# Kernel optimization log

Measured on AMD Instinct MI355X. Metric: run time of the kernel, lower is better.

The kernel has to match this reference:

```python
import numpy as np
import jax
import jax.numpy as jnp
from jax import lax

D_MODEL = 1024
BATCH = 32
SEQ = 256
DEPTH = 2
DEC_BATCH = 2
DEC_SEQ = 4096
PAST_LEN = 512

GRID_W = 64
HEAD_DIM = 64
N_BRANCH = 4
BRANCH_W = D_MODEL // N_BRANCH
A_HQ = BRANCH_W // HEAD_DIM
A_HKV = A_HQ // 2
WINDOW = 128
Q_BLOCK = 128
LRU_W = BRANCH_W
LRU_BLOCKS = 4
LRU_BW = LRU_W // LRU_BLOCKS
LRU_C = 8.0
CONV_W = 4
CONV_LEFT = CONV_W // 2
GDN_H = 4
GDN_DK = BRANCH_W // GDN_H
GDN_DV = BRANCH_W // GDN_H
CHUNK = 64
D_HQ = BRANCH_W // HEAD_DIM
D_HKV = D_HQ // 2
D_FF = 4 * D_MODEL
ROPE_BASE = 10000.0
EPS = 1e-6
NEG = -1e30
IN_WIDTHS = (A_HQ * HEAD_DIM, A_HKV * HEAD_DIM, A_HKV * HEAD_DIM,
             LRU_W, LRU_W,
             GDN_H * GDN_DK, GDN_H * GDN_DK, GDN_H * GDN_DV, GDN_H * GDN_DV, 2 * GDN_H, 2 * GDN_H,
             D_HQ * HEAD_DIM, D_HKV * HEAD_DIM, D_HKV * HEAD_DIM)
IN_COLS = sum(IN_WIDTHS)


def split_points():
    return tuple(int(s) for s in np.cumsum(IN_WIDTHS)[:-1])


def rms_norm(x, g):
    xf = x.astype(jnp.float32)
    y = xf * lax.rsqrt(jnp.mean(xf * xf, axis=-1, keepdims=True) + EPS)
    return (y * g.astype(jnp.float32)).astype(x.dtype)


def l2_normalize(x):
    return x * lax.rsqrt(jnp.sum(x * x, axis=-1, keepdims=True) + EPS)


def modulate(x, g, shift, scale):
    return rms_norm(x, g) * (1 + scale[:, None, :]) + shift[:, None, :]


def centred_dwconv(x, w):
    T = x.shape[1]
    xp = jnp.pad(x, ((0, 0), (CONV_LEFT, CONV_W - 1 - CONV_LEFT), (0, 0)))
    return sum(xp[:, j:j + T] * w[j] for j in range(CONV_W))


def axial_rope(T):
    rows = T // GRID_W
    row = jnp.repeat(jnp.arange(rows, dtype=jnp.float32), GRID_W)
    col = jnp.tile(jnp.arange(GRID_W, dtype=jnp.float32), rows)
    n_freq = HEAD_DIM // 4
    inv = ROPE_BASE ** (-jnp.arange(n_freq, dtype=jnp.float32) / n_freq)
    ang = jnp.stack([row[:, None] * inv, col[:, None] * inv], axis=1)
    return jnp.cos(ang), jnp.sin(ang)


def apply_rope(x, cos, sin):
    T = x.shape[1]
    shp = (T,) + (1,) * (x.ndim - 3) + cos.shape[1:]
    c = cos.reshape(shp)
    s = sin.reshape(shp)
    xr = x.astype(jnp.float32).reshape(x.shape[:-1] + (2, 2, HEAD_DIM // 4))
    x1 = xr[..., 0, :]
    x2 = xr[..., 1, :]
    out = jnp.stack([x1 * c - x2 * s, x2 * c + x1 * s], axis=-2)
    return out.reshape(x.shape).astype(x.dtype)


def sink_softmax(s, sink):
    if sink is None:
        return jax.nn.softmax(s, axis=-1)
    sk = sink.astype(jnp.float32)[:, :, None, None]
    m = jnp.maximum(jnp.max(s, axis=-1, keepdims=True), sk)
    e = jnp.exp(s - m)
    return e / (jnp.sum(e, axis=-1, keepdims=True) + jnp.exp(sk - m))


def attn_heads(q, k, v, qg, kg, hq, hkv):
    B, T, _ = q.shape
    q = rms_norm(q.reshape(B, T, hkv, hq // hkv, HEAD_DIM), qg)
    k = rms_norm(k.reshape(B, T, hkv, HEAD_DIM), kg)
    return q, k, v.reshape(B, T, hkv, HEAD_DIM)


def blocked_attention(q, k, v, sink):
    B, T, HKV, G, _ = q.shape
    nb = T // Q_BLOCK
    qb = jnp.moveaxis(q.reshape(B, nb, Q_BLOCK, HKV, G, HEAD_DIM), 1, 0)
    scale = HEAD_DIM ** -0.5

    def one_block(qi):
        s = jnp.einsum("bqhgd,bkhd->bhgqk", qi, k).astype(jnp.float32) * scale
        p = sink_softmax(s, sink).astype(v.dtype)
        return jnp.einsum("bhgqk,bkhd->bqhgd", p, v)

    o = lax.map(one_block, qb)
    return jnp.moveaxis(o, 0, 1).reshape(B, T, HKV * G * HEAD_DIM)


def banded_attention(q, k, v, ck, cv, sink):
    B, T, HKV, G, _ = q.shape
    nb = T // WINDOW
    qb = q.reshape(B, nb, WINDOW, HKV, G, HEAD_DIM)

    def band(t):
        tp = jnp.pad(t, ((0, 0), (WINDOW, WINDOW), (0, 0), (0, 0))).reshape(B, nb + 2, WINDOW, HKV, HEAD_DIM)
        return jnp.concatenate([tp[:, :-2], tp[:, 1:-1], tp[:, 2:]], axis=2)

    kb, vb = band(k), band(v)
    qpos = jnp.arange(nb)[:, None] * WINDOW + jnp.arange(WINDOW)[None]
    kpos = jnp.arange(nb)[:, None] * WINDOW - WINDOW + jnp.arange(3 * WINDOW)[None]
    valid = ((kpos >= 0) & (kpos < T))[:, None, :]
    mask = valid & (jnp.abs(qpos[:, :, None] - kpos[:, None, :]) <= WINDOW)
    scale = HEAD_DIM ** -0.5
    s_loc = jnp.einsum("bnqhgd,bnkhd->bnhgqk", qb, kb).astype(jnp.float32) * scale
    s_loc = jnp.where(mask[None, :, None, None], s_loc, NEG)
    s_ctx = jnp.einsum("bnqhgd,bkhd->bnhgqk", qb, ck).astype(jnp.float32) * scale
    p = sink_softmax(jnp.concatenate([s_ctx, s_loc], axis=-1), sink).astype(v.dtype)
    C = ck.shape[1]
    o = (jnp.einsum("bnhgqk,bkhd->bnqhgd", p[..., :C], cv)
         + jnp.einsum("bnhgqk,bnkhd->bnqhgd", p[..., C:], vb))
    return o.reshape(B, T, HKV * G * HEAD_DIM)


def rglru_direction(x, wr, br, wi, bi, lam, h0):
    B, T, _ = x.shape
    xb = x.reshape(B, T, LRU_BLOCKS, LRU_BW)
    r = jax.nn.sigmoid(jnp.einsum("btnc,ncd->btnd", xb, wr).reshape(B, T, LRU_W) + br)
    i = jax.nn.sigmoid(jnp.einsum("btnc,ncd->btnd", xb, wi).reshape(B, T, LRU_W) + bi)
    log_a = -LRU_C * r * jax.nn.softplus(-lam.astype(jnp.float32))
    a = jnp.exp(log_a)
    b = jnp.sqrt(-jnp.expm1(2.0 * log_a)) * (i * x)
    a_cum, h = lax.associative_scan(lambda e1, e2: (e1[0] * e2[0], e2[0] * e1[1] + e2[1]), (a, b), axis=1)
    h = h + a_cum * h0.astype(jnp.float32)[:, None, :]
    return h, h[:, -1]


def rglru_mixer(xr, gate, lp, st0):
    x = (centred_dwconv(xr, lp["lru_conv_w"]) + lp["lru_conv_b"]).astype(jnp.float32)
    hf, sf = rglru_direction(x, lp["lru_wr"][0], lp["lru_br"][0], lp["lru_wi"][0], lp["lru_bi"][0],
                             lp["lru_lam"][0], st0[:, 0])
    hb, sb = rglru_direction(jnp.flip(x, 1), lp["lru_wr"][1], lp["lru_br"][1], lp["lru_wi"][1],
                             lp["lru_bi"][1], lp["lru_lam"][1], st0[:, 1])
    y = (hf + jnp.flip(hb, 1)) * jax.nn.gelu(gate.astype(jnp.float32))
    return y.astype(xr.dtype), jnp.stack([sf, sb], axis=1)


def gdn_chunked(q, k, v, g, beta, s0):
    B, T, H, DK = q.shape
    DV = v.shape[-1]
    N = T // CHUNK

    def chunks(t):
        return jnp.moveaxis(t.reshape((B, N, CHUNK, H) + t.shape[3:]), 3, 1)

    q, k, v, g, beta = chunks(q), chunks(k), chunks(v), chunks(g), chunks(beta)
    gc = jnp.cumsum(g, axis=-1)
    idx = jnp.arange(CHUNK)
    incl = idx[:, None] >= idx[None, :]
    strict = idx[:, None] > idx[None, :]
    decay = jnp.exp(jnp.where(incl, gc[..., :, None] - gc[..., None, :], -jnp.inf))
    kk = jnp.einsum("bhnid,bhnjd->bhnij", k, k)
    lower = jnp.eye(CHUNK, dtype=jnp.float32) + jnp.where(strict, beta[..., None] * kk * decay, 0.0)
    rhs = jnp.concatenate([v * beta[..., None], k * (beta * jnp.exp(gc))[..., None]], axis=-1)
    sol = lax.linalg.triangular_solve(lower, rhs, left_side=True, lower=True)
    u, w = sol[..., :DV], sol[..., DV:]
    qk = jnp.einsum("bhnid,bhnjd->bhnij", q, k) * decay

    def step(S, xs):
        q_i, k_i, u_i, w_i, qk_i, gc_i = xs
        v_new = u_i - jnp.einsum("bhck,bhkv->bhcv", w_i, S)
        o = (jnp.einsum("bhck,bhkv->bhcv", q_i * jnp.exp(gc_i)[..., None], S)
             + jnp.einsum("bhij,bhjv->bhiv", qk_i, v_new))
        g_last = gc_i[..., -1:]
        S = (S * jnp.exp(g_last)[..., None]
             + jnp.einsum("bhck,bhcv->bhkv", k_i * jnp.exp(g_last - gc_i)[..., None], v_new))
        return S, o

    xs = tuple(jnp.moveaxis(t, 2, 0) for t in (q, k, u, w, qk, gc))
    S, o = lax.scan(step, s0.astype(jnp.float32), xs)
    o = jnp.moveaxis(jnp.moveaxis(o, 0, 2), 1, 3).reshape(B, T, H, DV)
    return o, S


def gdn_mixer(q, k, v, z, a, bb, lp, s0):
    B, T, _ = q.shape
    qkv = jax.nn.silu(centred_dwconv(jnp.concatenate([q, k, v], axis=-1), lp["gdn_conv_w"]).astype(jnp.float32))
    q, k, v = jnp.split(qkv, (GDN_H * GDN_DK, 2 * GDN_H * GDN_DK), axis=-1)
    q = l2_normalize(q.reshape(B, T, GDN_H, GDN_DK)) * (GDN_DK ** -0.5)
    k = l2_normalize(k.reshape(B, T, GDN_H, GDN_DK))
    v = v.reshape(B, T, GDN_H, GDN_DV)
    a = a.astype(jnp.float32).reshape(B, T, 2, GDN_H)
    g = -jnp.exp(lp["gdn_a_log"].astype(jnp.float32)) * jax.nn.softplus(a + lp["gdn_dt_bias"])
    beta = jax.nn.sigmoid(bb.astype(jnp.float32).reshape(B, T, 2, GDN_H))
    of, sf = gdn_chunked(q, k, v, g[:, :, 0], beta[:, :, 0], s0[:, 0])
    fl = lambda t: jnp.flip(t, 1)
    ob, sb = gdn_chunked(fl(q), fl(k), fl(v), fl(g[:, :, 1]), fl(beta[:, :, 1]), s0[:, 1])
    o = rms_norm(of + fl(ob), lp["gdn_norm_g"]) * jax.nn.silu(z.astype(jnp.float32).reshape(B, T, GDN_H, GDN_DV))
    return o.reshape(B, T, BRANCH_W).astype(z.dtype), jnp.stack([sf, sb], axis=1)


def token_mixing(h, lp, ctx, rope):
    B, T, _ = h.shape
    (aq, ak, av, lx, lg, gq, gk, gv, gz, ga, gb, dq, dk, dv) = jnp.split(h @ lp["w_in"], split_points(), axis=-1)
    aq, ak, av = attn_heads(aq, ak, av, lp["a_qn_g"], lp["a_kn_g"], A_HQ, A_HKV)
    dq, dk, dv = attn_heads(dq, dk, dv, lp["d_qn_g"], lp["d_kn_g"], D_HQ, D_HKV)
    sink = lp["a_sink"].reshape(A_HKV, A_HQ // A_HKV)
    if ctx is None:
        o_a = blocked_attention(aq, ak, av, sink)
        o_d = blocked_attention(dq, dk, dv, None)
        lru0 = jnp.zeros((B, 2, LRU_W), jnp.float32)
        gdn0 = jnp.zeros((B, 2, GDN_H, GDN_DK, GDN_DV), jnp.float32)
    else:
# ... rest of the reference not shown
```

## Files before the change

### kernel.hip

```cpp
#include <hip/hip_runtime.h>
#include <hip/hip_cooperative_groups.h>
#include <cstdio>
namespace cg = cooperative_groups;

#ifndef MULTI_LAUNCH
#define MULTI_LAUNCH 0
#endif
#ifndef PHM
#define PHM 0xFFFFFFFFu
#endif
#define PHON(b) ((PHM >> (b)) & 1u)
#ifndef DUPM
#define DUPM 0u
#endif
#define NREP(b) (1 + ((DUPM >> (b)) & 1u))

typedef unsigned short u16;
using bf16x8 = __attribute__((ext_vector_type(8))) short;
using f32x4 = __attribute__((ext_vector_type(4))) float;
using u32x4 = __attribute__((ext_vector_type(4))) unsigned;
#define DI __device__ __forceinline__
#define MFMA16(a, b, c) __builtin_amdgcn_mfma_f32_16x16x32_bf16((a), (b), (c), 0, 0, 0)

constexpr int NTOK = 16384;
// ... 324 lines not shown
      for (int j = 0; j < 4; ++j) { pp[i][j][0] = pack2(acc[i][j][0], acc[i][j][1]); pp[i][j][1] = pack2(acc[i][j][2], acc[i][j][3]); }
    zero_acc<4, 4>(acc);
    gemm_acc<4, 4, true>(acc, H, 1024, WM + (size_t)m * 1024 * 1024, 1024, 1024, smem,
                         m < 3 ? BR + (m + 1) * 256 : nullptr, 1024, WB + (size_t)(m + 1) * 1024 * 256, 256);
    {
      const int tid_ = ltid(), wn_ = (tid_ >> 6) & 1, lq_ = tid_ & 15;
      float bias4[4];
#pragma unroll
      for (int j = 0; j < 4; ++j) bias4[j] = bm[m * 1024 + n0 + wn_ * 64 + j * 16 + lq_];
#pragma unroll
      for (int i = 0; i < 4; ++i) {
#pragma unroll
        for (int j = 0; j < 4; ++j) {
          float v0 = bflo(am[i][j][0]) + sigm(acc[i][j][0] + bias4[j]) * bflo(pp[i][j][0]);
          float v1 = bfhi(am[i][j][0]) + sigm(acc[i][j][1] + bias4[j]) * bfhi(pp[i][j][0]);
          float v2 = bflo(am[i][j][1]) + sigm(acc[i][j][2] + bias4[j]) * bflo(pp[i][j][1]);
          float v3 = bfhi(am[i][j][1]) + sigm(acc[i][j][3] + bias4[j]) * bfhi(pp[i][j][1]);
          am[i][j][0] = pack2(v0, v1); am[i][j][1] = pack2(v2, v3);
          asm volatile("" : "+v"(am[i][j][0]), "+v"(am[i][j][1]));
          __builtin_amdgcn_sched_barrier(0);
        }
      }
    }
  }
  u16* C = (u16*)(p->ws + WS_MERGED);
  EPI_LOOP(4, 4) { int row = EPI_ROW(m0, 4), col = EPI_COL(n0, 4); const unsigned w = am[i][j][r >> 1]; C[(size_t)row * 1024 + col] = (u16)((r & 1) ? (w >> 16) : (w & 0xffffu)); }
}

DI void wout_item(KP p, int l, int mt, int nt, unsigned char* smem) {
  const int m0 = mt * (GMT * 32), n0 = nt * 128;
  f32x4 acc[GMT][4]; zero_acc<GMT, 4>(acc);
  gemm_acc<GMT, 4>(acc, (const u16*)(p->ws + WS_MERGED) + (size_t)m0 * 1024, 1024, (const u16*)(p->ws + WS_WO) + (size_t)n0 * 1024, 1024, 1024, smem);
  const float* g1 = (const float*)(p->ws + WS_MOD) + (l * 3 + mod_group(m0)) * 6144 + 2048;
  EPI_LOOP(GMT, 4) { int row = EPI_ROW(m0, GMT), col = EPI_COL(n0, 4); p->out[(size_t)row * DM + col] = x_in_row(p, l, row)[col] + g1[col] * acc[i][j][r]; }
}

DI void w1_item(KP p, int mt, int nt, unsigned char* smem) {
  const int m0 = mt * (GMT * 32), n0 = nt * 128;
  f32x4 acc[GMT][4]; zero_acc<GMT, 4>(acc);
  gemm_acc<GMT, 4>(acc, (const u16*)(p->ws + WS_H) + (size_t)m0 * 1024, 1024, (const u16*)(p->ws + WS_W1) + (size_t)n0 * 1024, 1024, 1024, smem);
  u16* C = (u16*)(p->ws + WS_HIDDEN);
  EPI_LOOP(GMT, 4) { int row = EPI_ROW(m0, GMT), col = EPI_COL(n0, 4); float v = fmaxf(acc[i][j][r], 0.f); C[(size_t)row * 4096 + col] = f2bf(v * v); }
}

DI void w2_item(KP p, int l, int mt, int nt, unsigned char* smem) {
  const int m0 = mt * (GMT * 32), n0 = nt * 128;
  f32x4 acc[GMT][4]; zero_acc<GMT, 4>(acc);
  gemm_acc<GMT, 4>(acc, (const u16*)(p->ws + WS_HIDDEN) + (size_t)m0 * 4096, 4096, (const u16*)(p->ws + WS_W2) + (size_t)n0 * 4096, 4096, 4096, smem);
  const float* g2 = (const float*)(p->ws + WS_MOD) + (l * 3 + mod_group(m0)) * 6144 + 5120;
  EPI_LOOP(GMT, 4) { int row = EPI_ROW(m0, GMT), col = EPI_COL(n0, 4); float* o = p->out + (size_t)row * DM + col; *o = *o + g2[col] * acc[i][j][r]; }
}

DI void prep_load(const u16* R, int lane, float (&hv)[12], float (&vv4)[4]) {
#pragma unroll
  for (int hh = 0; hh < 12; ++hh) {
    const int col = hh < 4 ? C_AQ + hh * 64 : (hh < 6 ? C_AK + (hh - 4) * 64 : (hh < 10 ? C_DQ + (hh - 6) * 64 : C_DK + (hh - 10) * 64));
    hv[hh] = bf2f(R[col + lane]);
  }
  vv4[0] = bf2f(R[C_AV + lane]); vv4[1] = bf2f(R[C_AV + 64 + lane]); vv4[2] = bf2f(R[C_DV + lane]); vv4[3] = bf2f(R[C_DV + 64 + lane]);
}
DI void prep_token(KP p, int l, int row, int lane, u16* R, const float (&hv)[12], const float (&vv4)[4]) {
  const bool lat = row >= 8192;
  float cs = 1.f, sn = 0.f;
  if (lat) {
    int t = (row - 8192) & 4095;
    int pos = (lane < 32) ? (t >> 6) : (t & 63);
    float inv = __expf(-(float)(lane & 15) * (9.210340371976184f / 16.f));
    float ang = (float)pos * inv;
    cs = __cosf(ang); sn = __sinf(ang);
  }
  const int b = row >> 8, t = row & 255;
#pragma unroll
  for (int hh = 0; hh < 12; ++hh) {
    int col; const float* g;
    if (hh < 4) { col = C_AQ + hh * 64; g = p->in[15] + l * 64; }
    else if (hh < 6) { col = C_AK + (hh - 4) * 64; g = p->in[16] + l * 64; }
    else if (hh < 10) { col = C_DQ + (hh - 6) * 64; g = p->in[29] + l * 64; }
    else { col = C_DK + (hh - 10) * 64; g = p->in[30] + l * 64; }
    float v = hv[hh];
    float ss = wave_sum(v * v);
    float y = v * rsqrtf(ss * (1.f / 64.f) + 1e-6f) * g[lane];
    if (lat) {
      float yp = __shfl_xor(y, 16, 64);
      y = ((lane & 31) < 16) ? (y * cs - yp * sn) : (y * cs + yp * sn);
    } else {
      if (hh == 4 || hh == 5) p->out[O_AK + ((size_t)(b * 2 + l) * 256 + t) * 128 + (hh - 4) * 64 + lane] = y;
      if (hh >= 10) p->out[O_DK + ((size_t)(b * 2 + l) * 256 + t) * 128 + (hh - 10) * 64 + lane] = y;
    }
    R[col + lane] = f2bf(y);
  }
  if (lat) {
    const int bl = (row - 8192) >> 12, tl = (row - 8192) & 4095;
    u16* VT = (u16*)(p->ws + WS_VT) + (size_t)lane * 4608 + 512 + tl;
#pragma unroll
    for (int q = 0; q < 4; ++q)
      VT[(size_t)(((q >> 1) * 2 + bl) * 2 + (q & 1)) * 64 * 4608] = f2bf(vv4[q]);
  }
  if (!lat) {
    size_t o = ((size_t)(b * 2 + l) * 256 + t) * 128;
    p->out[O_AV + o + lane] = vv4[0]; p->out[O_AV + o + 64 + lane] = vv4[1];
    p->out[O_DV + o + lane] = vv4[2]; p->out[O_DV + o + 64 + lane] = vv4[3];
  }
}
DI void prep_item(KP p, int l, int item) {
  const int tid = ltid(), lane = tid & 63, wave = tid >> 6;
  const int row0 = item * 8 + wave * 2;
  u16* R0 = (u16*)(p->ws + WS_INPROJ) + (size_t)row0 * LDI;
  u16* R1 = R0 + LDI;
  float hv0[12], vv0[4], hv1[12], vv1[4];
  prep_load(R0, lane, hv0, vv0); prep_load(R1, lane, hv1, vv1);
  prep_token(p, l, row0, lane, R0, hv0, vv0);
  prep_token(p, l, row0 + 1, lane, R1, hv1, vv1);
}

DI void kvc_item(KP p, int l, int item) {
  u16* KC = (u16*)(p->ws + WS_KC);
#pragma unroll
  for (int it = 0; it < 8; ++it) {
    int idx4 = item * 2048 + it * 256 + ltid();
    int e = idx4 * 4;
    int d = e & 63, key = (e >> 6) & 511, sel = e >> 15;
    int kv = sel & 1, kvh = (sel >> 1) & 1, b = (sel >> 2) & 1, mixer = sel >> 3;
    const float* srcb = mixer ? (kv ? p->in[6] : p->in[5]) : (kv ? p->in[4] : p->in[3]);
    const float* src = srcb + ((size_t)((b * 2 + l) * 512 + key) * 2 + kvh) * 64 + d;
    float4 v = *(const float4*)src;
    *(uint2*)(KC + e) = make_uint2(pack2(v.x, v.y), pack2(v.z, v.w));
    if (kv) {
      u16* VT = (u16*)(p->ws + WS_VT) + ((size_t)((mixer * 2 + b) * 2 + kvh) * 64 + d) * 4608 + key;
      VT[0] = f2bf(v.x); VT[4608] = f2bf(v.y); VT[2 * 4608] = f2bf(v.z); VT[3 * 4608] = f2bf(v.w);
    }
  }
}

DI void attn_item(KP p, int l, int it, unsigned char* smem) {
  u16* sK = (u16*)smem;
  u16* sVt = sK + 64 * 72;
  const int tid = ltid(), lane = tid & 63, wave = tid >> 6, lq = lane & 15, quad = lane >> 4;
  int kind, b, qh, qb;
  if (it < 512) { kind = it >> 8; int r = it & 255; b = r >> 7; qh = (r >> 5) & 3; qb = r & 31; }
  else { int r = it - 512; kind = 2 + (r >> 8); r &= 255; b = r >> 3; qh = (r >> 1) & 3; qb = r & 1; }
  const bool isD = (kind == 0 || kind == 3), lat = kind < 2;
  const int seqrow0 = lat ? 8192 + b * 4096 : b * 256;
  const int q0 = qb * 128, kvh = qh >> 1;
  const int qcol = (isD ? C_DQ : C_AQ) + qh * 64, kcol = (isD ? C_DK : C_AK) + kvh * 64, vcol = (isD ? C_DV : C_AV) + kvh * 64;
  const int ocol = (isD ? 768 : 0) + qh * 64;
  const int ncache = lat ? 8 : 0;
  int kt_lo = 0, kt_hi = lat ? 64 : 4;
  if (kind == 1) { kt_lo = max(0, 2 * qb - 2); kt_hi = min(64, 2 * qb + 4); }
  const int ntiles = ncache + kt_hi - kt_lo;
  const bool band = (kind == 1);
  const u16* INP = (const u16*)(p->ws + WS_INPROJ);
  const u16* KCk = (const u16*)(p->ws + WS_KC) + (size_t)((((isD ? 1 : 0) * 2 + b) * 2 + kvh) * 2) * 512 * 64;
  const u16* KCv = KCk + 512 * 64;
  const float sinkv = isD ? -1e30f : p->in[17][l * 4 + qh];

  bf16x8 qf[2][2];
#pragma unroll
  for (int nt = 0; nt < 2; ++nt)
#pragma unroll
    for (int s = 0; s < 2; ++s) qf[nt][s] = ld8(INP + (size_t)(seqrow0 + q0 + wave * 32 + nt * 16 + lq) * LDI + qcol + s * 32 + quad * 8);
  float mrun[2], lsum[2];
  f32x4 oacc[4][2];
#pragma unroll
  for (int nt = 0; nt < 2; ++nt) { mrun[nt] = sinkv; lsum[nt] = (!isD && quad == 0) ? 1.f : 0.f; }
#pragma unroll
  for (int dt = 0; dt < 4; ++dt)
#pragma unroll
    for (int nt = 0; nt < 2; ++nt) oacc[dt][nt] = f32x4{0.f, 0.f, 0.f, 0.f};

  const int key = tid >> 2, seg = (tid & 3) * 16;
  u32x4 rk[2], rv[2];
  const u16* VTp = (const u16*)(p->ws + WS_VT) + ((size_t)(((isD ? 1 : 0) * 2 + b) * 2 + kvh) * 64 + key) * 4608 + seg;
  auto tile_ptrs = [&](int t, const u16*& kp, const u16*& vp) {
    if (t < ncache) { kp = KCk + (size_t)(t * 64 + key) * 64 + seg; vp = VTp + t * 64; }
    else {
      const u16* rowp = INP + (size_t)(seqrow0 + (kt_lo + t - ncache) * 64 + key) * LDI; kp = rowp + kcol + seg;
      vp = lat ? VTp + 512 + (kt_lo + t - ncache) * 64 : rowp + vcol + seg;
    }
  };
  { const u16 *kp, *vp; tile_ptrs(0, kp, vp); rk[0] = *(const u32x4*)kp; rk[1] = *(const u32x4*)(kp + 8); rv[0] = *(const u32x4*)vp; rv[1] = *(const u32x4*)(vp + 8); }
  for (int t = 0; t < ntiles; ++t) {
    __syncthreads();
    *(u32x4*)(sK + key * 72 + seg) = rk[0]; *(u32x4*)(sK + key * 72 + seg + 8) = rk[1];
    if (lat) {
      *(u32x4*)(sVt + key * 72 + seg) = rv[0]; *(u32x4*)(sVt + key * 72 + seg + 8) = rv[1];
    } else {
      unsigned vv[8] = {rv[0].x, rv[0].y, rv[0].z, rv[0].w, rv[1].x, rv[1].y, rv[1].z, rv[1].w};
#pragma unroll
      for (int e = 0; e < 8; ++e) { sVt[(seg + 2 * e) * 72 + key] = (u16)(vv[e] & 0xffffu); sVt[(seg + 2 * e + 1) * 72 + key] = (u16)(vv[e] >> 16); }
    }
    __syncthreads();
    if (t + 1 < ntiles) { const u16 *kp, *vp; tile_ptrs(t + 1, kp, vp); rk[0] = *(const u32x4*)kp; rk[1] = *(const u32x4*)(kp + 8); rv[0] = *(const u32x4*)vp; rv[1] = *(const u32x4*)(vp + 8); }
    f32x4 sacc[4][2];
#pragma unroll
    for (int mt = 0; mt < 4; ++mt) {
      sacc[mt][0] = f32x4{0.f, 0.f, 0.f, 0.f}; sacc[mt][1] = f32x4{0.f, 0.f, 0.f, 0.f};
#pragma unroll
      for (int s = 0; s < 2; ++s) {
        bf16x8 ka = ld8(sK + (mt * 16 + lq) * 72 + s * 32 + quad * 8);
        sacc[mt][0] = MFMA16(ka, qf[0][s], sacc[mt][0]);
        sacc[mt][1] = MFMA16(ka, qf[1][s], sacc[mt][1]);
      }
    }
    const bool masked_tile = band && t >= ncache;
    const int kbase = (kt_lo + t - ncache) * 64;
    bf16x8 pf[2][2];
#pragma unroll
    for (int nt = 0; nt < 2; ++nt) {
      const int qi = q0 + wave * 32 + nt * 16 + lq;
      float tmax = -1e30f;
#pragma unroll
      for (int mt = 0; mt < 4; ++mt)
#pragma unroll
        for (int r = 0; r < 4; ++r) {
          float s = sacc[mt][nt][r] * 0.125f;
          if (masked_tile) { int kj = kbase + mt * 16 + quad * 4 + r; int dlt = qi - kj; if (dlt > 128 || dlt < -128) s = -1e30f; }
          sacc[mt][nt][r] = s; tmax = fmaxf(tmax, s);
        }
      tmax = fmaxf(tmax, __shfl_xor(tmax, 16, 64)); tmax = fmaxf(tmax, __shfl_xor(tmax, 32, 64));
      const float mnew = fmaxf(mrun[nt], tmax);
      const float alpha = __expf(mrun[nt] - mnew);
      float ps = 0.f;
#pragma unroll
      for (int mt = 0; mt < 4; ++mt)
#pragma unroll
        for (int r = 0; r < 4; ++r) { float e = __expf(sacc[mt][nt][r] - mnew); sacc[mt][nt][r] = e; ps += e; }
      lsum[nt] = lsum[nt] * alpha + ps; mrun[nt] = mnew;
#pragma unroll
      for (int dt = 0; dt < 4; ++dt)
#pragma unroll
        for (int r = 0; r < 4; ++r) oacc[dt][nt][r] *= alpha;
      pf[nt][0] = pack8(sacc[0][nt], sacc[1][nt]);
      pf[nt][1] = pack8(sacc[2][nt], sacc[3][nt]);
    }
#pragma unroll
    for (int dt = 0; dt < 4; ++dt)
#pragma unroll
      for (int s2 = 0; s2 < 2; ++s2) {
        bf16x8 va = ldperm(sVt + (dt * 16 + lq) * 72 + s2 * 32 + quad * 4);
        oacc[dt][0] = MFMA16(va, pf[0][s2], oacc[dt][0]);
        oacc[dt][1] = MFMA16(va, pf[1][s2], oacc[dt][1]);
      }
  }
  u16* BR = (u16*)(p->ws + WS_BRANCH);
#pragma unroll
  for (int nt = 0; nt < 2; ++nt) {
    float lt = lsum[nt]; lt += __shfl_xor(lt, 16, 64); lt += __shfl_xor(lt, 32, 64);
    const float inv = 1.f / lt;
    const size_t row = seqrow0 + q0 + wave * 32 + nt * 16 + lq;
#pragma unroll
    for (int dt = 0; dt < 4; ++dt)
      *(uint2*)(BR + row * 1024 + ocol + dt * 16 + quad * 4) = make_uint2(pack2(oacc[dt][nt][0] * inv, oacc[dt][nt][1] * inv), pack2(oacc[dt][nt][2] * inv, oacc[dt][nt][3] * inv));
  }
  __syncthreads();
}

DI int lru_xoff(int t, int c) { return t * 256 + (c ^ ((t & 7) << 3)); }
template <bool FINAL>
DI void lru_item(KP p, int l, int ci, unsigned char* smem) {
  u16* sxb = (u16*)smem;
  u16* sla = sxb + 32 * 256;
  u16* sbv = sla + 32 * 256;
  u16* shf = sbv + 32 * 256;
  const int tid = ltid(), ch = tid, lane = tid & 63, n = tid >> 6, lq = lane & 15, quad = lane >> 4;
  const int r0 = ci * 32;
  const bool lat = r0 >= 8192;
  int b, T, seqrow0;
  if (!lat) { b = r0 >> 8; T = 256; seqrow0 = b * 256; } else { b = (r0 - 8192) >> 12; T = 4096; seqrow0 = 8192 + b * 4096; }
  const int t0 = r0 - seqrow0;
  const u16* INP = (const u16*)(p->ws + WS_INPROJ);
  __syncthreads();
  {
    const float* cw = p->in[18] + l * 4 * 256;
    const float w0 = cw[ch], w1 = cw[256 + ch], w2 = cw[512 + ch], w3 = cw[768 + ch], cb = p->in[19][l * 256 + ch];
    auto ld = [&](int t) -> float { return (t >= 0 && t < T) ? bf2f(INP[(size_t)(seqrow0 + t) * LDI + C_LX + ch]) : 0.f; };
    float xin[35];
#pragma unroll
    for (int q = 0; q < 35; ++q) xin[q] = ld(t0 - 2 + q);
#pragma unroll
    for (int t = 0; t < 32; ++t) sxb[lru_xoff(t, ch)] = f2bf(xin[t] * w0 + xin[t + 1] * w1 + xin[t + 2] * w2 + xin[t + 3] * w3 + cb);
  }
  __syncthreads();
  const int nch = T / 32, c = t0 / 32;
  float* LC = (float*)(p->ws + WS_LRUC);
  bf16x8 af[2][2];
#pragma unroll
  for (int mt = 0; mt < 2; ++mt)
#pragma unroll
    for (int s2 = 0; s2 < 2; ++s2) af[mt][s2] = ld8(sxb + lru_xoff(mt * 16 + lq, n * 64 + s2 * 32 + quad * 8));
  for (int dir = 0; dir < 2; ++dir) {
    bf16x8 wf[2][4][2];
    {
      const u32x4* WF = (const u32x4*)(p->ws + WS_LRUW);
#pragma unroll
      for (int g = 0; g < 2; ++g)
#pragma unroll
        for (int j = 0; j < 4; ++j)
#pragma unroll
          for (int s2 = 0; s2 < 2; ++s2)
            wf[g][j][s2] = __builtin_bit_cast(bf16x8, WF[(size_t)((((((l * 2 + dir) * 2 + g) * 4 + n) * 4 + j) * 2 + s2)) * 64 + lane]);
    }
#pragma unroll
    for (int j = 0; j < 4; ++j) {
      f32x4 acc[2][2];
#pragma unroll
      for (int g = 0; g < 2; ++g) {
        f32x4 a0 = {0.f, 0.f, 0.f, 0.f}, a1 = {0.f, 0.f, 0.f, 0.f};
#pragma unroll
        for (int s2 = 0; s2 < 2; ++s2) { a0 = MFMA16(af[0][s2], wf[g][j][s2], a0); a1 = MFMA16(af[1][s2], wf[g][j][s2], a1); }
        acc[g][0] = a0; acc[g][1] = a1;
      }
      const int cc = n * 64 + j * 16 + lq;
      const float br = p->in[21][(l * 2 + dir) * 256 + cc], bi = p->in[23][(l * 2 + dir) * 256 + cc];
      const float sp = softplusf_(-p->in[24][(l * 2 + dir) * 256 + cc]);
#pragma unroll
      for (int mt = 0; mt < 2; ++mt)
#pragma unroll
        for (int r = 0; r < 4; ++r) {
          const int t = mt * 16 + quad * 4 + r;
          const float la = -8.f * sigm(acc[0][mt][r] + br) * sp;
          const float xt = bf2f(sxb[lru_xoff(t, cc)]);
          const float bb = sqrtf(-expm1f(2.f * la)) * sigm(acc[1][mt][r] + bi) * xt;
          sla[t * 256 + cc] = f2bf(la); sbv[t * 256 + cc] = f2bf(bb);
        }
    }
    __syncthreads();
    float h = 0.f, lasum = 0.f;
    if (FINAL) {
      h = lat ? p->in[7][((b * 2 + l) * 2 + dir) * 256 + ch] : 0.f;
      const int ncar = dir == 0 ? c : nch - 1 - c;
      const int cstart = dir == 0 ? ci - c : ci - c + nch - 1, cstep = dir == 0 ? 1 : -1;
      for (int q0 = 0; q0 < ncar; q0 += 16) {
        float ca[16], chh[16];
#pragma unroll
        for (int q = 0; q < 16; ++q) {
          const int qq = q0 + q < ncar ? q0 + q : ncar - 1;
          const float* C = LC + ((size_t)((cstart + cstep * qq) * 2 + dir) * 2) * 256;
          ca[q] = C[ch]; chh[q] = C[256 + ch];
        }
#pragma unroll
        for (int q = 0; q < 16; ++q) if (q0 + q < ncar) h = ca[q] * h + chh[q];
      }
    }
#pragma unroll 1
    for (int s8 = 0; s8 < 32; s8 += 16) {
      float gv[16];
      if (FINAL && dir == 1) {
#pragma unroll
        for (int q = 0; q < 16; ++q) gv[q] = bf2f(INP[(size_t)(r0 + 31 - s8 - q) * LDI + C_LG + ch]);
      }
#pragma unroll
      for (int q = 0; q < 16; ++q) {
        const int st = s8 + q;
        const int t = dir == 0 ? st : 31 - st;
        const float la = bf2f(sla[t * 256 + ch]);
        h = __expf(la) * h + bf2f(sbv[t * 256 + ch]);
        lasum += la;
        if (FINAL) {
          if (dir == 0) shf[t * 256 + ch] = f2bf(h);
          else ((u16*)(p->ws + WS_BRANCH))[(size_t)(r0 + t) * 1024 + 256 + ch] = f2bf((bf2f(shf[t * 256 + ch]) + h) * gelu_tanh(gv[q]));
        }
      }
    }
    if (!FINAL) { float* C = LC + ((size_t)(ci * 2 + dir) * 2) * 256; C[ch] = __expf(lasum); C[256 + ch] = h; }
    else if (!lat) {
      if (dir == 0 && c == nch - 1) p->out[O_LRU + ((size_t)(b * 2 + l) * 2 + 0) * 256 + ch] = h;
      if (dir == 1 && c == 0) p->out[O_LRU + ((size_t)(b * 2 + l) * 2 + 1) * 256 + ch] = h;
    }
    __syncthreads();
  }
}

template <int DIR, bool ISW>
DI void gdn_solve(const float* L, const u16* src, const float* sb_, const float* se_, u16* UW) {
  float sol[64];
#pragma unroll
  for (int i = 0; i < 64; ++i) {
    float s = bf2f(src[(DIR == 0 ? i : 63 - i) * 72]) * sb_[i];
    if (ISW) s *= se_[i];
    float s0 = 0.f, s1 = 0.f, s2 = 0.f, s3 = 0.f;
#pragma unroll
    for (int j4 = 0; j4 < (i + 3) / 4; ++j4) {
      float4 lv = *(const float4*)(L + i * 64 + j4 * 4);
      if (j4 * 4 + 0 < i) s0 += lv.x * sol[j4 * 4 + 0];
      if (j4 * 4 + 1 < i) s1 += lv.y * sol[j4 * 4 + 1];
      if (j4 * 4 + 2 < i) s2 += lv.z * sol[j4 * 4 + 2];
      if (j4 * 4 + 3 < i) s3 += lv.w * sol[j4 * 4 + 3];
      if ((j4 & 3) == 3) asm volatile("" ::: "memory");
    }
    s -= (s0 + s1) + (s2 + s3);
    sol[i] = s;
    UW[i * 128] = f2bf(s);
    asm volatile("" ::: "memory");
  }
}

// ... 212 lines not shown
      const int qrow = dir ? 63 - (mt * 16 + lq) : mt * 16 + lq;
#pragma unroll
      for (int s2 = 0; s2 < 2; ++s2) acc = MFMA16(ldperm(sQ + qrow * 72 + s2 * 32 + quad * 4), sfr[s2], acc);
#pragma unroll
      for (int r = 0; r < 4; ++r) acc[r] *= seg_[dir * 64 + mt * 16 + quad * 4 + r];
#pragma unroll
      for (int s2 = 0; s2 < 2; ++s2) acc = MFMA16(ldperm(sQK + (dir * 64 + mt * 16 + lq) * 72 + s2 * 32 + quad * 4), vfr[s2], acc);
#pragma unroll
      for (int r = 0; r < 4; ++r) {
        const int c = mt * 16 + quad * 4 + r;
        const int tk = dir ? 63 - c : c;
        float* d = so + tk * 65 + wave * 16 + lq;
        if (dir == 0) *d = acc[r]; else *d += acc[r];
      }
    }
    __syncthreads();
  }
  const float gn = p->in[28][l * 64 + lane];
  float zv[16];
#pragma unroll
  for (int q = 0; q < 16; ++q)
    zv[q] = bf2f(((const u16*)(p->ws + WS_INPROJ))[((size_t)cgi * 64 + wave * 16 + q) * LDI + C_GZ + hd * 64 + lane]);
#pragma unroll
  for (int q = 0; q < 16; ++q) {
    const int c = wave * 16 + q;
    const size_t row = (size_t)cgi * 64 + c;
    float o = so[c * 65 + lane];
    float ss = wave_sum(o * o);
    float y = o * rsqrtf(ss * (1.f / 64.f) + 1e-6f) * gn * siluf_(zv[q]);
    ((u16*)(p->ws + WS_BRANCH))[row * 1024 + 512 + hd * 64 + lane] = f2bf(y);
  }
}

#define XB_TMO      128
#define XB_XCNT(j)  (256  + 64 * (j))
#define XB_XSUB(j)  (1280 + 64 * (j))
#define XB_XGEN(j)  (2304 + 64 * (j))
#define XB_TOP      3328
#define XB_TOPGEN   3392
#define XB_SPIN_CAP (1u << 20)
#define LAS __attribute__((address_space(3)))
DI unsigned xb_ld(unsigned* q) { return __hip_atomic_load(q, __ATOMIC_RELAXED, __HIP_MEMORY_SCOPE_AGENT); }
DI unsigned xb_add(unsigned* q, unsigned v) { return __hip_atomic_fetch_add(q, v, __ATOMIC_RELAXED, __HIP_MEMORY_SCOPE_AGENT); }
DI unsigned xb_xcc_id() { return (unsigned)__builtin_amdgcn_s_getreg((3 << 11) | 20) & 0xFu; }
#define XB_SPIN(cond, bar) do { unsigned _sp = 0; while (cond) { __builtin_amdgcn_s_sleep(1); \
    if ((++_sp & 255u) == 0u) { if (xb_ld(&(bar)[XB_TMO])) break; if (_sp > XB_SPIN_CAP) { atomicAdd(&(bar)[XB_TMO], 1u); break; } } } } while (0)
DI void xcd_barrier_complete(unsigned* bar, unsigned x, unsigned& nloc, unsigned& nx) {
  const unsigned G = gridDim.x;
  unsigned sum, cnt, mine, sp = 0u;
  for (;;) {
    sum = 0u; cnt = 0u; mine = 0u;
#pragma unroll
    for (unsigned j = 0; j < 16; ++j) { const unsigned c = xb_ld(&bar[XB_XCNT(j)]); sum += c; cnt += (c > 0u) ? 1u : 0u; mine = (j == x) ? c : mine; }
    if (sum == G) break;
    __builtin_amdgcn_s_sleep(1);
    if ((++sp & 255u) == 0u) { if (xb_ld(&bar[XB_TMO])) break; if (sp > XB_SPIN_CAP) { atomicAdd(&bar[XB_TMO], 1u); break; } }
  }
  nloc = mine > 0u ? mine : 1u; nx = cnt > 0u ? cnt : 1u;
}
DI void xcd_barrier(unsigned* bar, volatile LAS unsigned* st) {
  asm volatile("s_waitcnt vmcnt(0)" ::: "memory");
  __syncthreads();
  if (ltid() == 0) {
    const unsigned x = xb_xcc_id();
    __builtin_amdgcn_s_waitcnt(0);
    unsigned nloc = st[0], nx = st[1];
    if (nloc == 0u) { xcd_barrier_complete(bar, x, nloc, nx); st[0] = nloc; st[1] = nx; }
    const unsigned old = xb_add(&bar[XB_XSUB(x)], 1u);
    const unsigned gen = old / nloc;
    if (old + 1u == (gen + 1u) * nloc) {
      __builtin_amdgcn_fence(__ATOMIC_RELEASE, "agent");
      asm volatile("s_waitcnt vmcnt(0)" ::: "memory");
      const unsigned og = xb_add(&bar[XB_TOP], 1u);
      const unsigned tg = og / nx;
      if (og + 1u == (tg + 1u) * nx) xb_add(&bar[XB_TOPGEN], 1u);
      else XB_SPIN(xb_ld(&bar[XB_TOPGEN]) == tg, bar);
      __builtin_amdgcn_fence(__ATOMIC_ACQUIRE, "agent");
      xb_add(&bar[XB_XGEN(x)], 1u);
      asm volatile("s_waitcnt vmcnt(0)" ::: "memory");
    } else {
      XB_SPIN(xb_ld(&bar[XB_XGEN(x)]) == gen, bar);
      __builtin_amdgcn_fence(__ATOMIC_ACQUIRE, "agent");
      asm volatile("s_waitcnt vmcnt(0)" ::: "memory");
    }
  }
  __syncthreads();
}


#define FOR_TILES(MTI, NTI, SM, SN, CALL)                                                      \
  do {                                                                                         \
    if (G % 8 != 0) { for (int it_ = B; it_ < (MTI) * (NTI); it_ += G) { const int mt = it_ / (NTI), nt = it_ % (NTI); CALL; } } \
    else {                                                                                     \
      const int xcd_ = B & 7, j_ = B >> 3, J_ = G >> 3;                                        \
      const int nsm_ = ((MTI) + (SM) - 1) / (SM), nsn_ = ((NTI) + (SN) - 1) / (SN);            \
      for (int s_ = xcd_; s_ < nsm_ * nsn_; s_ += 8) {                                         \
        const int sm_ = s_ / nsn_, sn_ = s_ % nsn_;                                            \
        for (int t_ = j_; t_ < (SM) * (SN); t_ += J_) {                                        \
          const int mt = sm_ * (SM) + t_ / (SN), nt = sn_ * (SN) + t_ % (SN);                  \
          if (mt < (MTI) && nt < (NTI)) { CALL; }                                              \
        }                                                                                      \
      }                                                                                        \
    }                                                                                          \
  } while (0)

constexpr int NPHASE = 21;
__global__ void __launch_bounds__(256, 2) mk(Params p_unused, int ph_lo, int ph_hi) {
  extern __shared__ __attribute__((aligned(1024))) unsigned char smem[];
  int& s_item = *(int*)(smem + SMEM_BYTES);
  u32x4& xb_words = *(u32x4*)(smem + SMEM_BYTES + 16);
  const int G = gridDim.x, B = blockIdx.x;
  const bool fused = ph_hi - ph_lo > 1;
  if (fused) {
    if (ltid() == 0) { xb_words = u32x4{0u, 0u, 0u, 0u}; (void)xb_add(&((unsigned*)(((KP)__builtin_amdgcn_kernarg_segment_ptr())->ws + WS_BAR))[XB_XCNT(xb_xcc_id())], 1u); }
    __syncthreads();
  }
  for (int ph = ph_lo; ph < ph_hi; ++ph) {
    KP p = (KP)__builtin_amdgcn_kernarg_segment_ptr();
    asm volatile("" : "+s"(p));
    if (ph == 0) {
      for (int it = B; it < 192 + CONV_ITEMS + 64; it += G) { for (int rep = 0; rep < NREP(0); ++rep) { if (it < 192) mod_item(p, it, smem); else if (it < 192 + CONV_ITEMS) convert_item(p, 0, it - 192, smem); else lruw_item(p, it - 192 - CONV_ITEMS); } }
    } else {
      const int l = (ph - 1) / 10, sub = (ph - 1) % 10;
      switch (sub) {
        case 0:
          for (int it = B; it < 2048 + (l ? CONV_ITEMS : 0); it += G) { if (it < 2048) norm_item<0>(p, l, it); else convert_item(p, l, it - 2048, smem); }
          break;
        case 1: FOR_TILES(128, 21, 8, 7, inproj_item(p, mt, nt, smem)); break;
        case 2:
          for (int it = B; it < 1024 + 512 + 64 + 2048; it += G) {
            if (it < 1024) { for (int rep = 0; rep < NREP(4); ++rep) gdn1_item(p, l, it, smem); }
            else if (it < 1536) { for (int rep = 0; rep < NREP(5); ++rep) lru_item<false>(p, l, it - 1024, smem); }
            else if (it < 1600) { if (PHON(6)) kvc_item(p, l, it - 1536); }
            else if (PHON(6)) prep_item(p, l, it - 1600);
          }
          break;
        case 3: {
          int* ctr = (int*)(p->ws + WS_CTR) + l;
          for (;;) {
            __syncthreads();
            if (ltid() == 0) s_item = atomicAdd(ctr, 1);
            __syncthreads();
            const int it = s_item;
            if (it >= 16 + 256 + 256 + 256 + 512 + 512) break;
            if (it < 16) gdn2_item(p, l, it, smem);
            else if (it < 272) { for (int rep = 0; rep < NREP(8); ++rep) attn_item(p, l, it - 16, smem); }
            else if (it < 528) gdn2_item(p, l, it - 272 + 16, smem);
            else if (it < 784) { for (int rep = 0; rep < NREP(8); ++rep) attn_item(p, l, it - 528 + 256, smem); }
            else if (it < 1296) { for (int rep = 0; rep < NREP(9); ++rep) lru_item<true>(p, l, it - 784, smem); }
            else for (int rep = 0; rep < NREP(8); ++rep) attn_item(p, l, it - 1296 + 512, smem);
          }
        } break;
        case 4: for (int it = B; it < 1024; it += G) gdnfin_item(p, l, it, smem); break;
        case 5: FOR_TILES(128, 8, 8, 8, merge_item(p, l, mt, nt, smem)); break;
        case 6: FOR_TILES(128, 8, 8, 8, wout_item(p, l, mt, nt, smem)); break;
        case 7: for (int it = B; it < 2048; it += G) norm_item<1>(p, l, it); break;
        case 8: FOR_TILES(128, 32, 8, 8, w1_item(p, mt, nt, smem)); break;
        case 9: FOR_TILES(128, 8, 8, 8, w2_item(p, l, mt, nt, smem)); break;
      }
    }
    if (ph + 1 < ph_hi) {
      if (ph == ph_lo) cg::this_grid().sync();
      else for (int rep = 0; rep < NREP(1); ++rep) xcd_barrier((unsigned*)(p->ws + WS_BAR), (volatile LAS unsigned*)&xb_words);
    }
  }
}

extern "C" void kernel_launch(void* const* d_in, const int* in_sizes, int n_in, void* d_out, int out_size, void* d_ws, size_t ws_size, hipStream_t stream) {
  static int grid_blocks = 0;
  if (!grid_blocks) {
    int dev = 0, cus = 0, per_cu = 0;
    (void)hipGetDevice(&dev);
    (void)hipDeviceGetAttribute(&cus, hipDeviceAttributeMultiprocessorCount, dev);
    if (hipFuncSetAttribute((const void*)mk, hipFuncAttributeMaxDynamicSharedMemorySize, DYN_LDS) != hipSuccess) fprintf(stderr, "kernel_launch: hipFuncSetAttribute failed\n");
    (void)hipOccupancyMaxActiveBlocksPerMultiprocessor(&per_cu, mk, 256, DYN_LDS);
    if (per_cu < 1) per_cu = 1;
    if (per_cu > 2) per_cu = 2;
    grid_blocks = cus * per_cu;
    if (ws_size < WS_END) fprintf(stderr, "kernel_launch: workspace too small: %zu < %zu\n", ws_size, (size_t)WS_END);
  }
  if (hipMemsetAsync((char*)d_ws + WS_CTR, 0, 256 + 3456 * 4 + 256, stream) != hipSuccess) fprintf(stderr, "kernel_launch: memset failed\n");
  Params p{};
  for (int i = 0; i < 37; ++i) p.in[i] = (const float*)d_in[i];
  p.out = (float*)d_out; p.ws = (unsigned char*)d_ws;
#if MULTI_LAUNCH
  for (int ph = 0; ph < NPHASE; ++ph) hipLaunchKernelGGL(mk, dim3(grid_blocks), dim3(256), DYN_LDS, stream, p, ph, ph + 1);
#else
  int lo = 0, hi = NPHASE;
  void* args[] = {&p, &lo, &hi};
  hipError_t e = hipLaunchCooperativeKernel((void*)mk, dim3(grid_blocks), dim3(256), args, DYN_LDS, stream);
  if (e != hipSuccess) fprintf(stderr, "cooperative launch failed: %s (grid %d)\n", hipGetErrorString(e), grid_blocks);
#endif
}
```

Before: 2.688 ms.

## Double-buffer attention KV prefetch and use exp2 with conditional rescale

In the attention item, K/V global loads are now prefetched two tiles ahead using two register sets instead of one, so more memory latency is hidden behind the MFMA work. Softmax scores are pre-scaled by log2(e) so that exp2 can replace expf. The rescale of the output accumulator is skipped when no lane's running max changed. A debug NREP repeat hook is also added to the merge phase, and it is inactive by default. The extra prefetch buffer raises register pressure, which may lower occupancy.

```diff
diff --git a/kernel.hip b/kernel.hip
--- a/kernel.hip
+++ b/kernel.hip
@@ -500,7 +500,8 @@
   const u16* INP = (const u16*)(p->ws + WS_INPROJ);
   const u16* KCk = (const u16*)(p->ws + WS_KC) + (size_t)((((isD ? 1 : 0) * 2 + b) * 2 + kvh) * 2) * 512 * 64;
   const u16* KCv = KCk + 512 * 64;
-  const float sinkv = isD ? -1e30f : p->in[17][l * 4 + qh];
+  constexpr float SC2 = 0.125f * 1.4426950408889634f;
+  const float sinkv = isD ? -1e30f : p->in[17][l * 4 + qh] * 1.4426950408889634f;
 
   bf16x8 qf[2][2];
 #pragma unroll
@@ -517,7 +518,8 @@
     for (int nt = 0; nt < 2; ++nt) oacc[dt][nt] = f32x4{0.f, 0.f, 0.f, 0.f};
 
   const int key = tid >> 2, seg = (tid & 3) * 16;
-  u32x4 rk[2], rv[2];
+  struct KVReg { u32x4 k[2], v[2]; };
+  KVReg R0, R1;
   const u16* VTp = (const u16*)(p->ws + WS_VT) + ((size_t)(((isD ? 1 : 0) * 2 + b) * 2 + kvh) * 64 + key) * 4608 + seg;
   auto tile_ptrs = [&](int t, const u16*& kp, const u16*& vp) {
     if (t < ncache) { kp = KCk + (size_t)(t * 64 + key) * 64 + seg; vp = VTp + t * 64; }
@@ -526,19 +528,24 @@
       vp = lat ? VTp + 512 + (kt_lo + t - ncache) * 64 : rowp + vcol + seg;
     }
   };
-  { const u16 *kp, *vp; tile_ptrs(0, kp, vp); rk[0] = *(const u32x4*)kp; rk[1] = *(const u32x4*)(kp + 8); rv[0] = *(const u32x4*)vp; rv[1] = *(const u32x4*)(vp + 8); }
-  for (int t = 0; t < ntiles; ++t) {
+  auto kvload = [&](int t, KVReg& R) {
+    const u16 *kp, *vp; tile_ptrs(t, kp, vp);
+    R.k[0] = *(const u32x4*)kp; R.k[1] = *(const u32x4*)(kp + 8); R.v[0] = *(const u32x4*)vp; R.v[1] = *(const u32x4*)(vp + 8);
+  };
+  kvload(0, R0);
+  if (ntiles > 1) kvload(1, R1);
+  auto step = [&](int t, KVReg& R) {
     __syncthreads();
-    *(u32x4*)(sK + key * 72 + seg) = rk[0]; *(u32x4*)(sK + key * 72 + seg + 8) = rk[1];
+    *(u32x4*)(sK + key * 72 + seg) = R.k[0]; *(u32x4*)(sK + key * 72 + seg + 8) = R.k[1];
     if (lat) {
-      *(u32x4*)(sVt + key * 72 + seg) = rv[0]; *(u32x4*)(sVt + key * 72 + seg + 8) = rv[1];
+      *(u32x4*)(sVt + key * 72 + seg) = R.v[0]; *(u32x4*)(sVt + key * 72 + seg + 8) = R.v[1];
     } else {
-      unsigned vv[8] = {rv[0].x, rv[0].y, rv[0].z, rv[0].w, rv[1].x, rv[1].y, rv[1].z, rv[1].w};
+      unsigned vv[8] = {R.v[0].x, R.v[0].y, R.v[0].z, R.v[0].w, R.v[1].x, R.v[1].y, R.v[1].z, R.v[1].w};
 #pragma unroll
       for (int e = 0; e < 8; ++e) { sVt[(seg + 2 * e) * 72 + key] = (u16)(vv[e] & 0xffffu); sVt[(seg + 2 * e + 1) * 72 + key] = (u16)(vv[e] >> 16); }
     }
     __syncthreads();
-    if (t + 1 < ntiles) { const u16 *kp, *vp; tile_ptrs(t + 1, kp, vp); rk[0] = *(const u32x4*)kp; rk[1] = *(const u32x4*)(kp + 8); rv[0] = *(const u32x4*)vp; rv[1] = *(const u32x4*)(vp + 8); }
+    if (t + 2 < ntiles) kvload(t + 2, R);
     f32x4 sacc[4][2];
 #pragma unroll
     for (int mt = 0; mt < 4; ++mt) {
@@ -561,23 +568,27 @@
       for (int mt = 0; mt < 4; ++mt)
 #pragma unroll
         for (int r = 0; r < 4; ++r) {
-          float s = sacc[mt][nt][r] * 0.125f;
-          if (masked_tile) { int kj = kbase + mt * 16 + quad * 4 + r; int dlt = qi - kj; if (dlt > 128 || dlt < -128) s = -1e30f; }
-          sacc[mt][nt][r] = s; tmax = fmaxf(tmax, s);
+          float sv_ = sacc[mt][nt][r] * SC2;
+          if (masked_tile) { int kj = kbase + mt * 16 + quad * 4 + r; int dlt = qi - kj; if (dlt > 128 || dlt < -128) sv_ = -1e30f; }
+          sacc[mt][nt][r] = sv_; tmax = fmaxf(tmax, sv_);
         }
       tmax = fmaxf(tmax, __shfl_xor(tmax, 16, 64)); tmax = fmaxf(tmax, __shfl_xor(tmax, 32, 64));
-      const float mnew = fmaxf(mrun[nt], tmax);
-      const float alpha = __expf(mrun[nt] - mnew);
+      const float mold = mrun[nt];
+      const float mnew = fmaxf(mold, tmax);
       float ps = 0.f;
 #pragma unroll
       for (int mt = 0; mt < 4; ++mt)
 #pragma unroll
-        for (int r = 0; r < 4; ++r) { float e = __expf(sacc[mt][nt][r] - mnew); sacc[mt][nt][r] = e; ps += e; }
-      lsum[nt] = lsum[nt] * alpha + ps; mrun[nt] = mnew;
-#pragma unroll
-      for (int dt = 0; dt < 4; ++dt)
-#pragma unroll
-        for (int r = 0; r < 4; ++r) oacc[dt][nt][r] *= alpha;
+        for (int r = 0; r < 4; ++r) { float e = __builtin_amdgcn_exp2f(sacc[mt][nt][r] - mnew); sacc[mt][nt][r] = e; ps += e; }
+      if (__any(mnew != mold)) {
+        const float alpha = __builtin_amdgcn_exp2f(mold - mnew);
+        lsum[nt] *= alpha;
+#pragma unroll
+        for (int dt = 0; dt < 4; ++dt)
+#pragma unroll
+          for (int r = 0; r < 4; ++r) oacc[dt][nt][r] *= alpha;
+      }
+      lsum[nt] += ps; mrun[nt] = mnew;
       pf[nt][0] = pack8(sacc[0][nt], sacc[1][nt]);
       pf[nt][1] = pack8(sacc[2][nt], sacc[3][nt]);
     }
@@ -589,7 +600,8 @@
         oacc[dt][0] = MFMA16(va, pf[0][s2], oacc[dt][0]);
         oacc[dt][1] = MFMA16(va, pf[1][s2], oacc[dt][1]);
       }
-  }
+  };
+  for (int t = 0; t < ntiles; t += 2) { step(t, R0); if (t + 1 < ntiles) step(t + 1, R1); }
   u16* BR = (u16*)(p->ws + WS_BRANCH);
 #pragma unroll
   for (int nt = 0; nt < 2; ++nt) {
@@ -1108,7 +1120,7 @@
           }
         } break;
         case 4: for (int it = B; it < 1024; it += G) gdnfin_item(p, l, it, smem); break;
-        case 5: FOR_TILES(128, 8, 8, 8, merge_item(p, l, mt, nt, smem)); break;
+        case 5: for (int rep = 0; rep < NREP(11); ++rep) FOR_TILES(128, 8, 8, 8, merge_item(p, l, mt, nt, smem)); break;
         case 6: FOR_TILES(128, 8, 8, 8, wout_item(p, l, mt, nt, smem)); break;
         case 7: for (int it = B; it < 2048; it += G) norm_item<1>(p, l, it); break;
         case 8: FOR_TILES(128, 32, 8, 8, w1_item(p, mt, nt, smem)); break;
```

After: 2.673 ms. Within noise of the previous version (-0.6%).
